# Kernel tuning notes

Hardware: AMD Instinct MI355X
Metric: run time of the kernel (lower is better)

The kernel has to match this reference:

```python
import functools
import jax
import jax.numpy as jnp
from jax import lax

D_MODEL = 2048
BATCH = 1
SEQ = 8192
DEPTH = 2
DEC_BATCH = 32
DEC_SEQ = 8
PAST_LEN = 8192

HEAD_DIM = 128
N_HEADS_TOTAL = D_MODEL // HEAD_DIM
H_M = N_HEADS_TOTAL // 2
H_A = N_HEADS_TOTAL - H_M
DK_M = HEAD_DIM // 2
DV_M = HEAD_DIM
MLSTM_CHUNK = 64
DILATIONS = ((128, 1), (512, 4), (2048, 16))
MAX_WINDOW = 2048
ATT_BLOCK = 128
ROPE_THETA = 10000.0
D_FF = 5632
CONV_W = 3
ALPHA = (2 * DEPTH) ** 0.25
BETA = (8 * DEPTH) ** -0.25
LN_EPS = 1e-5
HEAD_NORM_EPS = 1e-6
IN_SIZES = (H_M * DK_M, H_M * DK_M, H_M * DV_M, H_M * DV_M, H_M, H_M,
            H_A * HEAD_DIM, H_A * HEAD_DIM, H_A * HEAD_DIM)
D_IN = sum(IN_SIZES)


def _layer_norm(x, g, b):
    xf = x.astype(jnp.float32)
    mu = jnp.mean(xf, -1, keepdims=True)
    var = jnp.mean(jnp.square(xf - mu), -1, keepdims=True)
    y = (xf - mu) * lax.rsqrt(var + LN_EPS) * g.astype(jnp.float32) + b.astype(jnp.float32)
    return y.astype(x.dtype)


def _rope(x, pos):
    half = HEAD_DIM // 2
    inv = ROPE_THETA ** (-jnp.arange(half, dtype=jnp.float32) / half)
    ang = pos.astype(jnp.float32)[:, None] * inv[None, :]
    cos = jnp.cos(ang)[None, :, None, :]
    sin = jnp.sin(ang)[None, :, None, :]
    xf = x.astype(jnp.float32)
    x1, x2 = xf[..., :half], xf[..., half:]
    return jnp.concatenate([x1 * cos - x2 * sin, x2 * cos + x1 * sin], -1).astype(x.dtype)


def _split_cols(p):
    outs, start = [], 0
    for n in IN_SIZES:
        outs.append(p[..., start:start + n])
        start += n
    return outs


def _project_in(u, w_in, b_gate, pos):
    B, T, _ = u.shape
    f32 = jnp.float32
    qm, km, vm, om, ig, fg, qa, ka, va = _split_cols(u @ w_in)
    qm = qm.reshape(B, T, H_M, DK_M).astype(f32)
    km = km.reshape(B, T, H_M, DK_M).astype(f32) * (DK_M ** -0.5)
    vm = vm.reshape(B, T, H_M, DV_M).astype(f32)
    ig = ig.astype(f32) + b_gate[0].astype(f32)
    lf = jax.nn.log_sigmoid(fg.astype(f32) + b_gate[1].astype(f32))
    qa = _rope(qa.reshape(B, T, H_A, HEAD_DIM), pos)
    ka = _rope(ka.reshape(B, T, H_A, HEAD_DIM), pos)
    va = va.reshape(B, T, H_A, HEAD_DIM)
    return qm, km, vm, om, ig, lf, qa, ka, va


def _mlstm_chunk(carry, inp):
    C0, n0, m0 = carry
    q, k, v, ig, lf = inp
    L = q.shape[1]
    b = jnp.cumsum(lf, axis=1)
    causal = jnp.arange(L)[:, None] >= jnp.arange(L)[None, :]
    dmat = b[:, :, None] - b[:, None] + ig[:, None]
    dmat = jnp.where(causal[None, :, :, None], dmat, -jnp.inf)
    m_inter = b + m0[:, None]
    m = jnp.maximum(m_inter, dmat.max(axis=2))
    w = jnp.exp(dmat - m[:, :, None])
    g = jnp.exp(m_inter - m)
    s = jnp.einsum('bthk,bshk->btsh', q, k) * w
    num = g[..., None] * jnp.einsum('bthk,bhkv->bthv', q, C0) + jnp.einsum('btsh,bshv->bthv', s, v)
    den = g * jnp.einsum('bthk,bhk->bth', q, n0) + s.sum(2)
    h = num / jnp.maximum(jnp.abs(den), jnp.exp(-m))[..., None]
    a = b[:, -1:] - b + ig
    m_end = jnp.maximum(b[:, -1] + m0, a.max(1))
    ws = jnp.exp(a - m_end[:, None])
    g_end = jnp.exp(b[:, -1] + m0 - m_end)
    C1 = g_end[..., None, None] * C0 + jnp.einsum('bsh,bshk,bshv->bhkv', ws, k, v)
    n1 = g_end[..., None] * n0 + jnp.einsum('bsh,bshk->bhk', ws, k)
    return (C1, n1, m_end), h


def _mlstm_prompt(q, k, v, ig, lf):
    B, S = q.shape[:2]
    L = MLSTM_CHUNK
    NC = S // L

    def chunks(x):
        return jnp.moveaxis(x.reshape((B, NC, L) + x.shape[2:]), 1, 0)

    f32 = jnp.float32
    init = (jnp.zeros((B, H_M, DK_M, DV_M), f32), jnp.zeros((B, H_M, DK_M), f32), jnp.zeros((B, H_M), f32))
    state, h = lax.scan(_mlstm_chunk, init, (chunks(q), chunks(k), chunks(v), chunks(ig), chunks(lf)))
    h = jnp.moveaxis(h, 0, 1).reshape(B, S, H_M, DV_M)
    return h, state


def _dilated_branch_prompt(q, k, v, window, dil):
    B, S, H, D = q.shape
    U = S // dil
    nb = -(-U // ATT_BLOCK)
    Up = nb * ATT_BLOCK

    def sub(x):
        return jnp.transpose(x.reshape(B, U, dil, H, D), (0, 2, 1, 3, 4))

    qs = jnp.pad(sub(q), ((0, 0), (0, 0), (0, Up - U), (0, 0), (0, 0))).reshape(B, dil, nb, ATT_BLOCK, H, D)

    def kwin(x):
        xp = jnp.pad(sub(x), ((0, 0), (0, 0), (ATT_BLOCK, Up - U), (0, 0), (0, 0)))
        xp = xp.reshape(B, dil, nb + 1, ATT_BLOCK, H, D)
        return jnp.concatenate([xp[:, :, :-1], xp[:, :, 1:]], axis=3)

    ks, vs = kwin(k), kwin(v)
    s = jnp.einsum('bgnqhd,bgnkhd->bgnhqk', qs, ks)
    qi = jnp.arange(ATT_BLOCK)[:, None]
    ki = jnp.arange(2 * ATT_BLOCK)[None, :]
    dist = qi + ATT_BLOCK - ki
    key_sub = jnp.arange(nb)[:, None, None] * ATT_BLOCK - ATT_BLOCK + ki[None]
    valid = (dist >= 0) & (dist <= window // dil) & (key_sub >= 0)
    s = jnp.where(valid[:, None], s, -jnp.inf)
    m = s.max(-1)
    p = jnp.exp(s - m[..., None])
    den = p.sum(-1)
    num = jnp.einsum('bgnhqk,bgnkhd->bgnqhd', p, vs)

    def unsub(y):
        y = y.reshape((B, dil, Up) + y.shape[4:])[:, :, :U]
        y = jnp.moveaxis(y, 1, 2)
        return y.reshape((B, S) + y.shape[3:])

    return unsub(num), unsub(jnp.swapaxes(m, -1, -2)), unsub(jnp.swapaxes(den, -1, -2))


def _dilated_branch_sample(q, k_all, v_all, window, dil):
    T = q.shape[1]
    n_buf = k_all.shape[1] - T
    J = window // dil + 1
    idx = n_buf + jnp.arange(T)[:, None] - dil * jnp.arange(J)[None, :]
    valid = idx >= 0
    idxc = jnp.maximum(idx, 0)
    kg = k_all[:, idxc]
    vg = v_all[:, idxc]
    s = jnp.einsum('bthd,btjhd->bthj', q, kg)
    s = jnp.where(valid[None, :, None, :], s, -jnp.inf)
    m = s.max(-1)
    p = jnp.exp(s - m[..., None])
    den = p.sum(-1)
    num = jnp.einsum('bthj,btjhd->bthd', p, vg)
    return num, m, den


def _combine(parts):
    M = parts[0][1]
    for _, m, _ in parts[1:]:
        M = jnp.maximum(M, m)
    num, m0, den0 = parts[0]
    w0 = jnp.exp(m0 - M)
    acc_num = w0[..., None] * num
    acc_den = w0 * den0
    for num, m, den in parts[1:]:
        w = jnp.exp(m - M)
        acc_num = acc_num + w[..., None] * num
        acc_den = acc_den + w * den
    return acc_num / acc_den[..., None]


def _mixer_merge(h, om, g_head, att, w_out):
    B, T = h.shape[:2]
    hn = h * lax.rsqrt(jnp.mean(h * h, -1, keepdims=True) + HEAD_NORM_EPS) * g_head.astype(jnp.float32)
    hm = hn.reshape(B, T, H_M * DV_M) * jax.nn.sigmoid(om.astype(jnp.float32))
    cat = jnp.concatenate([hm, att.reshape(B, T, H_A * HEAD_DIM)], -1).astype(w_out.dtype)
    return cat @ w_out


def _conv_ffn(u, buf, w_up, conv_w, conv_b, w_down):
    T = u.shape[1]
    gv = u @ w_up
    g, v = gv[..., :D_FF], gv[..., D_FF:]
    gp = jnp.concatenate([buf.astype(g.dtype), g], axis=1)
    acc = gp[:, 0:T] * conv_w[0]
    for j in range(1, CONV_W):
        acc = acc + gp[:, j:j + T] * conv_w[j]
    a = jax.nn.silu(acc + conv_b) * v
    return a @ w_down, gp[:, T:]


def _prompt_core(qm, km, vm, ig, lf, qa, ka, va):
    S = qm.shape[1]
    h, (C, n, m) = _mlstm_prompt(qm, km, vm, ig, lf)
    q = qa.astype(jnp.float32) * (HEAD_DIM ** -0.5)
    k = ka.astype(jnp.float32)
    v = va.astype(jnp.float32)
    att = _combine([_dilated_branch_prompt(q, k, v, w, d) for (w, d) in DILATIONS])
    wp = min(MAX_WINDOW, S)
    return h, att, (ka[:, S - wp:], va[:, S - wp:], C, n, m)


def _sample_core(qm, km, vm, ig, lf, qa, ka, va, cache_k, cache_v, C0, n0, m0):
    f32 = jnp.float32
    (C, n, m), h = _mlstm_chunk((C0.astype(f32), n0.astype(f32), m0.astype(f32)), (qm, km, vm, ig, lf))
    q = qa.astype(f32) * (HEAD_DIM ** -0.5)
    k_all = jnp.concatenate([cache_k.astype(f32), ka.astype(f32)], axis=1)
    v_all = jnp.concatenate([cache_v.astype(f32), va.astype(f32)], axis=1)
    att = _combine([_dilated_branch_sample(q, k_all, v_all, w, d) for (w, d) in DILATIONS])
    return h, att, (ka, va, C, n, m)


def _trunk_layer(x, c, pos, core, conv_buf, w_ada, b_ada, w_in, b_gate, g_head, w_out,
                 ln1_g, ln1_b, w_up, conv_w, conv_b, w_down, ln2_g, ln2_b):
    mod = (jax.nn.silu(c) @ w_ada + b_ada)[:, None, :]
    sh1, sc1, gt1, sh2, sc2, gt2 = jnp.split(mod, 6, axis=-1)
    u = x * (1 + sc1) + sh1
    qm, km, vm, om, ig, lf, qa, ka, va = _project_in(u, w_in, b_gate, pos)
    h, att, mix_state = core(qm, km, vm, ig, lf, qa, ka, va)
    mix = _mixer_merge(h, om, g_head, att, w_out)
    x = _layer_norm(ALPHA * x + (1 + gt1) * mix, ln1_g, ln1_b)
    u2 = x * (1 + sc2) + sh2
    f, new_buf = _conv_ffn(u2, conv_buf, w_up, conv_w, conv_b, w_down)
    x = _layer_norm(ALPHA * x + (1 + gt2) * f, ln2_g, ln2_b)
    return x, mix_state, new_buf


def setup_inputs(seed: int = 0) -> dict:
    key = jax.random.key(seed)
    ks = jax.random.split(key, 32)
    f32 = jnp.float32

    def nrm(k, shape, s):
        return s * jax.random.normal(k, shape, f32)

    wb = min(MAX_WINDOW, PAST_LEN)
    b_gate = jnp.stack([nrm(ks[0], (DEPTH, H_M), 0.1),
                        jnp.linspace(3.0, 6.0, H_M, dtype=f32)[None, :] + nrm(ks[1], (DEPTH, H_M), 0.1)], axis=1)
    return {
        'x_prompt': nrm(ks[2], (BATCH, SEQ, D_MODEL), 1.0),
        'x_sample': nrm(ks[3], (DEC_BATCH, DEC_SEQ, D_MODEL), 1.0),
        'cache_k_win': nrm(ks[4], (DEPTH, DEC_BATCH, wb, H_A, HEAD_DIM), 1.0),
        'cache_v_win': nrm(ks[5], (DEPTH, DEC_BATCH, wb, H_A, HEAD_DIM), 1.0),
        'state_C': nrm(ks[6], (DEPTH, DEC_BATCH, H_M, DK_M, DV_M), 1.0),
        'state_n': nrm(ks[7], (DEPTH, DEC_BATCH, H_M, DK_M), 1.0),
        'state_m': nrm(ks[8], (DEPTH, DEC_BATCH, H_M), 1.0),
        'state_conv': nrm(ks[9], (DEPTH, DEC_BATCH, CONV_W - 1, D_FF), 1.0),
        'c_prompt': nrm(ks[10], (BATCH, D_MODEL), 1.0),
        'c_sample': nrm(ks[11], (DEC_BATCH, D_MODEL), 1.0),
# ... rest of the reference not shown
```

## Files before the change

### kernel.hip

```cpp
#include <hip/hip_runtime.h>
#include <cstdio>
#include <cstdint>
namespace pg8 {
#define PG8_LAS __attribute__((address_space(3)))
typedef unsigned short bf16_t;
typedef short bf16x8 __attribute__((ext_vector_type(8)));
typedef float f32x4 __attribute__((ext_vector_type(4)));
typedef unsigned u32x4 __attribute__((ext_vector_type(4)));
constexpr int BM = 256, BK = 64, HALF = 128, HTB = HALF * BK * 2  , STAGE_BYTES = 8 * HTB, NXCD = 8, WGM = 8;

__host__ __device__ __forceinline__ int lds_byte(int r, int c) { const int st = (r >> 4) * 2 + (c >> 5), rr = r & 15, cc = c & 31, ob = rr * 64 + cc * 2; return st * 1024 + (ob ^ (((ob >> 9) & 1) << 5)); }
__host__ __device__ __forceinline__ void stage_rc(int b, int& R, int& C) { const int st = b / 1024, sb = b % 1024, swz = sb ^ (((sb >> 9) & 1) << 5); R = (st >> 1) * 16 + swz / 64; C = (st & 1) * 32 + (swz % 64) / 2; }
__host__ __device__ __forceinline__ int perm32(int rho) { const int n = rho >> 4, i = rho & 15; return 8 * (i >> 2) + 4 * n + (i & 3); }

struct Unit { int pm, pn, ks; };
struct Gemm { const bf16_t* A; const bf16_t* Bt; int M, N, K, ld; };

struct StaticOrder {
    int nM, nN, nwg, G, c;
    __host__ __device__ void init(int M, int N, int G_, int c_) { nM = M / BM; nN = N / BM; nwg = nM * nN; G = G_; c = c_; }
    __host__ __device__ bool next(int i, Unit& u) const {
        const long L = (long)i * G + c; if (L >= nwg) return false;
        int wgid = (int)L; { const int q = nwg / NXCD, r = nwg % NXCD, xcd = wgid % NXCD, off = wgid / NXCD; wgid = (xcd < r ? xcd * (q + 1) : r * (q + 1) + (xcd - r) * q) + off; }
        const int nig = WGM * nN, gid = wgid / nig, fm = gid * WGM, gsz = (nM - fm) < WGM ? (nM - fm) : WGM;
// ... 313 lines not shown
        for (int i = tid; i < 33 * 32; i += NTHR) { const int r = i >> 5, c = i & 31; float s = 0.f;
#pragma unroll
            for (int w = 0; w < 8; ++w) s += red[(w * 33 + r) * 32 + c];
            stf(MOD + ((size_t)l * 33 + r) * NMOD + n0 + c, s + ldf(b_ada + (size_t)l * NMOD + n0 + c)); }
        __syncthreads();
    }
}
DI void load_gate_w(const float* w_in_l, LAS float* Wg, int tid) {
    for (int i = tid; i < DM * 16; i += NTHR) { const int k = i >> 4, c = i & 15; Wg[c * DM + k] = ldf(w_in_l + (size_t)k * DIN + 3072 + c); }
}
DI void gate_row(const f32x4 (&v)[8], const LAS float* Wg, const float* bgate, float* IG, float* LF, int row, int lane) {
    float p[16];
#pragma unroll
    for (int c = 0; c < 16; ++c) { float a = 0.f;
#pragma unroll
        for (int j = 0; j < 8; ++j) { const f32x4 w = *(const LAS f32x4*)(Wg + c * DM + 256 * j + 4 * lane); a += v[j].x * w.x + v[j].y * w.y + v[j].z * w.z + v[j].w * w.w; }
        p[c] = a; asm volatile("" ::: "memory"); }
    float q[8], r[4], t2[2], t1;
    { const bool hi = (lane & 32) != 0;
#pragma unroll
      for (int i = 0; i < 8; ++i) { const float keep = hi ? p[8 + i] : p[i], send = hi ? p[i] : p[8 + i]; q[i] = keep + __shfl_xor(send, 32); } }
    { const bool hi = (lane & 16) != 0;
#pragma unroll
      for (int i = 0; i < 4; ++i) { const float keep = hi ? q[4 + i] : q[i], send = hi ? q[i] : q[4 + i]; r[i] = keep + __shfl_xor(send, 16); } }
    { const bool hi = (lane & 8) != 0;
#pragma unroll
      for (int i = 0; i < 2; ++i) { const float keep = hi ? r[2 + i] : r[i], send = hi ? r[i] : r[2 + i]; t2[i] = keep + __shfl_xor(send, 8); } }
    { const bool hi = (lane & 4) != 0; const float keep = hi ? t2[1] : t2[0], send = hi ? t2[0] : t2[1]; t1 = keep + __shfl_xor(send, 4); }
    t1 += __shfl_xor(t1, 2); t1 += __shfl_xor(t1, 1);
    if ((lane & 3) == 0) { const int c = (lane >> 2) & 15;
        const float x = t1 + ldf(bgate + c);
        if (c < 8) stf(IG + (size_t)row * 8 + c, x); else stf(LF + (size_t)row * 8 + (c - 8), logsigmoidf_(x)); }
}
DI void modulate_row(const float* xrow, const float* sh, const float* sc, bf16* urow, const LAS float* Wg, const float* bgate, float* IG, float* LF, int row, int lane) {
    f32x4 u[8];
#pragma unroll
    for (int j = 0; j < 8; ++j) { const int col = 4 * lane + 256 * j; const f32x4 v = ld4(xrow + col), a = ld4(sc + col), b = ld4(sh + col);
        u[j] = v * (a + 1.f) + b; u32x2 o; o.x = pk2(u[j].x, u[j].y); o.y = pk2(u[j].z, u[j].w); st8(urow + col, o); }
    gate_row(u, Wg, bgate, IG, LF, row, lane);
}
DI void ln_row(const float* yrow, const float* slab, int nslab, const float* res, const float* gate, const float* g, const float* b, float* xo, const float* sh, const float* sc, bf16* urow,
               const LAS float* Wg, bool gates, const float* bgate, float* IG, float* LF, int row, int lane) {
    f32x4 v[8]; float s = 0.f;
    if (yrow) {
#pragma unroll
        for (int j = 0; j < 8; ++j) v[j] = ld4(yrow + 4 * lane + 256 * j);
    } else {
#pragma unroll
        for (int j = 0; j < 8; ++j) { const int col = 4 * lane + 256 * j; f32x4 a = ld4(slab + col);
            for (int q = 1; q < nslab; ++q) a += ld4(slab + (size_t)q * NSMP * DM + col);
            v[j] = ld4(res + col) * ALPHA_RES + (ld4(gate + col) + 1.f) * a; }
    }
#pragma unroll
    for (int j = 0; j < 8; ++j) s += (v[j].x + v[j].y) + (v[j].z + v[j].w);
    const float mean = wave_sum(s) * (1.f / DM); float s2 = 0.f;
#pragma unroll
    for (int j = 0; j < 8; ++j) { v[j] = v[j] - mean; s2 += (v[j].x * v[j].x + v[j].y * v[j].y) + (v[j].z * v[j].z + v[j].w * v[j].w); }
    const float rstd = 1.f / sqrtf(wave_sum(s2) * (1.f / DM) + 1e-5f);
#pragma unroll
    for (int j = 0; j < 8; ++j) { const int col = 4 * lane + 256 * j; const f32x4 gg = ld4(g + col), bb = ld4(b + col); const f32x4 o = v[j] * rstd * gg + bb; st4(xo + col, o);
        if (urow) { const f32x4 a = ld4(sc + col), c = ld4(sh + col); v[j] = o * (a + 1.f) + c; u32x2 w; w.x = pk2(v[j].x, v[j].y); w.y = pk2(v[j].z, v[j].w); st8(urow + col, w); } }
    if (gates) gate_row(v, Wg, bgate, IG, LF, row, lane);
}
#define XB_TMO      128
#define XB_XCNT(j)  (256  + 64 * (j))
#define XB_XSUB(j)  (1280 + 64 * (j))
#define XB_XGEN(j)  (2304 + 64 * (j))
#define XB_TOP      3328
#define XB_TOPGEN   3392
#define XCD_BAR_WORDS 3456
#define XB_SPIN_CAP (1u << 18)

__device__ __forceinline__ unsigned xb_ld(unsigned* p)              { return __hip_atomic_load(p, __ATOMIC_RELAXED, __HIP_MEMORY_SCOPE_AGENT); }
__device__ __forceinline__ unsigned xb_add(unsigned* p, unsigned v) { return __hip_atomic_fetch_add(p, v, __ATOMIC_RELAXED, __HIP_MEMORY_SCOPE_AGENT); }
__device__ __forceinline__ unsigned xb_xcc_id() { return (unsigned)__builtin_amdgcn_s_getreg((3 << 11) | 20) & 0xFu; }
#define XB_SPIN(cond, bar) do { unsigned _sp = 0; while (cond) { __builtin_amdgcn_s_sleep(1); \
    if ((++_sp & 255u) == 0u) { if (xb_ld(&(bar)[XB_TMO])) break; if (_sp > XB_SPIN_CAP) { atomicAdd(&(bar)[XB_TMO], 1u); break; } } } } while (0)

struct XcdBarrier {
    unsigned* bar; unsigned x;
    volatile LAS unsigned* st;
};

__device__ __forceinline__ XcdBarrier xcd_barrier_post(unsigned* bar, volatile LAS unsigned* st) {
    XcdBarrier b; b.bar = bar; b.x = xb_xcc_id(); b.st = st;
    if (threadIdx.x == 0) (void)xb_add(&bar[XB_XCNT(b.x)], 1u);
    return b;
}
__device__ __forceinline__ void xcd_barrier_complete(unsigned* bar, unsigned x, unsigned& nloc, unsigned& nx) {
    const unsigned G = gridDim.x * gridDim.y * gridDim.z;
    unsigned sum, cnt, mine, sp = 0u;
    for (;;) {
        sum = 0u; cnt = 0u; mine = 0u;
#pragma unroll
        for (unsigned j = 0; j < 16; ++j) { const unsigned c = xb_ld(&bar[XB_XCNT(j)]); sum += c; cnt += (c > 0u) ? 1u : 0u; mine = (j == x) ? c : mine; }
// ... 514 lines not shown
        const int ld = 2 * br;
#pragma unroll 5
        for (int jj = 0; jj < 65; ++jj) { const int j = 2 * jj + half; const bool ok = j <= 128; const int idx = 2048 + t - ((ok ? j : 0) << ld);
            f32x4 kv;
            if (idx >= 2048) { const u32x2 w = ld8(P + (size_t)(R0 + idx - 2048) * PW + 4096 + head * 128 + 4 * r31); kv.x = bflo(w.x); kv.y = bfhi(w.x); kv.z = bflo(w.y); kv.w = bfhi(w.y); }
            else kv = ld4(ckb + (size_t)idx * 1024);
            float s = q.x * kv.x + q.y * kv.y + q.z * kv.z + q.w * kv.w;
            s += __shfl_xor(s, 1); s += __shfl_xor(s, 2); s += __shfl_xor(s, 4); s += __shfl_xor(s, 8); s += __shfl_xor(s, 16);
            if (r31 == 0 && ok) sc[j] = s; }
        LDS_WAIT();
        float s0 = sc[lane], s1 = sc[64 + lane], s2 = (lane == 0) ? sc[128] : -INFINITY;
        const float m = wave_max(fmaxf(s0, fmaxf(s1, s2)));
        s0 = fexp2(s0 - m); s1 = fexp2(s1 - m); s2 = fexp2(s2 - m);
        const float l = wave_sum(s0 + s1 + s2);
        sc[lane] = s0; sc[64 + lane] = s1; if (lane == 0) sc[128] = s2;
        LDS_WAIT();
        f32x4 acc = {0.f, 0.f, 0.f, 0.f};
#pragma unroll 5
        for (int jj = 0; jj < 65; ++jj) { const int j = 2 * jj + half; const bool ok = j <= 128; const int idx = 2048 + t - ((ok ? j : 0) << ld);
            f32x4 vv;
            if (idx >= 2048) { const u32x2 w = ld8(P + (size_t)(R0 + idx - 2048) * PW + 5120 + head * 128 + 4 * r31); vv.x = bflo(w.x); vv.y = bfhi(w.x); vv.z = bflo(w.y); vv.w = bfhi(w.y); }
            else vv = ld4(cvb + (size_t)idx * 1024);
            const float p = ok ? sc[ok ? j : 0] : 0.f;
            acc += vv * p; }
        acc.x += __shfl_xor(acc.x, 32); acc.y += __shfl_xor(acc.y, 32); acc.z += __shfl_xor(acc.z, 32); acc.w += __shfl_xor(acc.w, 32);
        const float Mn = fmaxf(Mr, m), fa = fexp2(Mr - Mn), fb = fexp2(m - Mn);
        Ar = Ar * fa + acc * fb; Lr = Lr * fa + l * fb; Mr = Mn;
        LDS_WAIT();
    }
    if (half == 0) { const float inv = 1.f / Lr; u32x2 w; w.x = pk2(Ar.x * inv, Ar.y * inv); w.y = pk2(Ar.z * inv, Ar.w * inv);
        st8(CAT + (size_t)(R0 + t) * DM + 1024 + head * 128 + 4 * r31, w); }
}

DI void conv_task(const bf16* GV, bf16* ACT, const float* cw, const float* cb, const float* sconv, int e) {
    int row0, nrows, cg; f32x4 gm2[2], gm1[2];
    if (e < 256 * 704) { const int rc = e / 704; cg = e % 704; row0 = rc * 32; nrows = 32;
        if (rc == 0) { gm2[0] = gm2[1] = gm1[0] = gm1[1] = (f32x4){0.f, 0.f, 0.f, 0.f}; }
        else { const u32x4 a = ld16(GV + (size_t)(row0 - 2) * NUP + cg * 8), b = ld16(GV + (size_t)(row0 - 1) * NUP + cg * 8);
            gm2[0] = (f32x4){bflo(a.x), bfhi(a.x), bflo(a.y), bfhi(a.y)}; gm2[1] = (f32x4){bflo(a.z), bfhi(a.z), bflo(a.w), bfhi(a.w)};
            gm1[0] = (f32x4){bflo(b.x), bfhi(b.x), bflo(b.y), bfhi(b.y)}; gm1[1] = (f32x4){bflo(b.z), bfhi(b.z), bflo(b.w), bfhi(b.w)}; }
    } else { const int e2 = e - 256 * 704, bb = e2 / 704; cg = e2 % 704; row0 = SEQ + 8 * bb; nrows = 8;
        const float* s0 = sconv + ((size_t)bb * 2) * DFF + cg * 8;
        gm2[0] = ld4(s0); gm2[1] = ld4(s0 + 4); gm1[0] = ld4(s0 + DFF); gm1[1] = ld4(s0 + DFF + 4); }
    const int c0 = cg * 8;
    const f32x4 w0a = ld4(cw + c0), w0b = ld4(cw + c0 + 4), w1a = ld4(cw + DFF + c0), w1b = ld4(cw + DFF + c0 + 4), w2a = ld4(cw + 2 * DFF + c0), w2b = ld4(cw + 2 * DFF + c0 + 4);
    const f32x4 ba = ld4(cb + c0), bb4 = ld4(cb + c0 + 4);
    for (int r = 0; r < nrows; ++r) { const size_t ro = (size_t)(row0 + r) * NUP + c0;
        const u32x4 gw = ld16(GV + ro), vw = ld16(GV + ro + DFF);
        const f32x4 g0 = {bflo(gw.x), bfhi(gw.x), bflo(gw.y), bfhi(gw.y)}, g1 = {bflo(gw.z), bfhi(gw.z), bflo(gw.w), bfhi(gw.w)};
        const f32x4 v0 = {bflo(vw.x), bfhi(vw.x), bflo(vw.y), bfhi(vw.y)}, v1 = {bflo(vw.z), bfhi(vw.z), bflo(vw.w), bfhi(vw.w)};
        const f32x4 x0 = gm2[0] * w0a + gm1[0] * w1a + g0 * w2a + ba, x1 = gm2[1] * w0b + gm1[1] * w1b + g1 * w2b + bb4;
        u32x4 o; o.x = pk2(siluf_(x0.x) * v0.x, siluf_(x0.y) * v0.y); o.y = pk2(siluf_(x0.z) * v0.z, siluf_(x0.w) * v0.w);
        o.z = pk2(siluf_(x1.x) * v1.x, siluf_(x1.y) * v1.y); o.w = pk2(siluf_(x1.z) * v1.z, siluf_(x1.w) * v1.w);
        st16(ACT + (size_t)(row0 + r) * DFF + c0, o);
        gm2[0] = gm1[0]; gm2[1] = gm1[1]; gm1[0] = g0; gm1[1] = g1; }
}

#ifndef MK_SPLIT
#define MK_SPLIT 0
#endif
constexpr int N_PHASES = 22;
struct Args { const float* in[24]; float* out; unsigned char* ws; int ph_lo, ph_hi, li, pad; };

typedef const Args __attribute__((address_space(4)))* KArgs;
struct GOrder {
    pg8::StaticOrder so; int mode, nS, nUnits, G, c; pg8::Unit one;
    DI bool next(int i, pg8::Unit& u) const {
        if (mode == 0) return so.next(i, u);
        if (mode == 1) { const int L = i * G + c; if (L >= nUnits) return false; u.pm = 32; u.pn = L / nS; u.ks = L % nS; return true; }
        if (i) return false; u = one; return true;
    }
    DI void a_ready(const pg8::Unit&) const {}
    DI void done(const pg8::Unit&) const {}
};
DI GOrder order_static(int M, int N, int G, int c) { GOrder o; o.so.init(M, N, G, c); o.mode = 0; o.nS = 1; o.nUnits = 0; o.G = G; o.c = c; o.one = pg8::Unit{0, 0, 0}; return o; }
DI GOrder order_split(int nN, int nS, int G, int c) { GOrder o; o.so.init(256, 256, G, c); o.mode = 1; o.nS = nS; o.nUnits = nN * nS; o.G = G; o.c = c; o.one = pg8::Unit{0, 0, 0}; return o; }
DI GOrder order_one(int pm, int pn) { GOrder o; o.so.init(256, 256, 1, 0); o.mode = 2; o.nS = 1; o.nUnits = 1; o.G = 1; o.c = 0; o.one = pg8::Unit{pm, pn, 0}; return o; }
DI int dequeue(gu32* qw, volatile LAS unsigned* slot, int tid) {
    __syncthreads();
    if (tid == 0) *slot = __hip_atomic_fetch_add(qw, 1u, RLX_AGENT);
    __syncthreads();
    return (int)*slot;
}

__global__ void __launch_bounds__(NTHR, 2) mk_fwd(Args a) {
    extern __shared__ __attribute__((aligned(16))) unsigned char lds_raw[];
    LAS unsigned char* lds = (LAS unsigned char*)lds_raw;
    const unsigned ldsbase = (unsigned)(size_t)lds_raw;
    const int tid = threadIdx.x, lane = tid & 63, wave = __builtin_amdgcn_readfirstlane(tid >> 6);
    const int G = gridDim.x, bid = blockIdx.x;
    volatile LAS unsigned* MISC = (volatile LAS unsigned*)(lds + MISC_OFF);
    for (int u = tid; u < (LDS_BYTES - LDSCTL_OFF) / 4; u += NTHR) ((LAS unsigned*)(lds + LDSCTL_OFF))[u] = 0u;
    __syncthreads();
    unsigned char* const ws = a.ws; float* const out0 = a.out;
    const KArgs ka0 = (KArgs)__builtin_amdgcn_kernarg_segment_ptr();
    XcdBarrier bar = xcd_barrier_post((unsigned*)ws + CW_BAR + a.li * XCD_BAR_WORDS, MISC + 8);
    const int lo = a.ph_lo, hi = a.ph_hi;
#ifndef MK_MASK
#define MK_MASK 0xFFFFFFFFu
#endif
#ifndef MK_DBL
#define MK_DBL 0u
#endif
#ifndef MK_C
#define MK_C 15
#endif
#define RUN(k) (lo <= (k) && (k) < hi)
#define EN(j) ((MK_MASK >> (j)) & 1u)
#define REPS(j) (((MK_DBL >> (j)) & 1u) ? 2 : 1)
#define SEAM(k) do { if (RUN(k) && RUN((k) + 1)) xcd_barrier(bar); } while (0)
#define PH() int ln = lane, td = tid; unsigned char* wsl = ws; float* out = out0; KArgs ka = ka0; asm volatile("" : "+v"(ln), "+v"(td), "+s"(wsl), "+s"(out), "+s"(ka)); \
             const int gw = bid * NWAVES + wave, ngw = G * NWAVES, gt = bid * NTHR + td, ngt = G * NTHR; (void)ln; (void)td; (void)gw; (void)ngw; (void)gt; (void)ngt; (void)out; (void)ka
#define W_(T, off) ((T*)(wsl + (off)))
#define IN_(k) (ka->in[k])
#define QW_(q) ((gu32*)wsl + CW_Q + 64 * (q))
#define PHQ() ln = lane; td = tid; wsl = ws; out = out0; ka = ka0; asm volatile("" : "+v"(ln), "+v"(td), "+s"(wsl), "+s"(out), "+s"(ka))

    if (EN(0) && RUN(0)) for (int rep_ = 0; rep_ < REPS(0); ++rep_) {
        { PH(); p0_mod(IN_(8), IN_(9), IN_(10), IN_(11), W_(float, WS_MOD), lds, bid, G, td, wave, ln); }
        { PH(); p0_rope(W_(float, WS_ROPE), W_(float, WS_ROPE) + 8200 * 64, gt, ngt); }
        { PH(); p0_weights(IN_(12), IN_(15), IN_(18), IN_(21), wsl, lds, gw, ngw, wave, ln); }
        __syncthreads();
    }
    SEAM(0);
    if (EN(1) && RUN(1)) for (int rep_ = 0; rep_ < REPS(1); ++rep_) { PH(); const float* xp = IN_(0); const float* xs = IN_(1);
        load_gate_w(IN_(12), (LAS float*)lds, td); __syncthreads();
        for (int row = gw; row < MR; row += ngw) { const float* x = row < SEQ ? xp + (size_t)row * DM : xs + (size_t)(row - SEQ) * DM; const float* mr = W_(float, WS_MOD) + (size_t)mod_row(row) * NMOD;
            modulate_row(x, mr, mr + DM, W_(bf16, WS_U) + (size_t)row * DM, (const LAS float*)lds, IN_(13), W_(float, WS_IG), W_(float, WS_LF), row, ln); }
        __syncthreads();
    }
    SEAM(1);
    for (int l = 0; l < 2; ++l) {
        const int pb = 2 + 10 * l;
        if (EN(2) && RUN(pb + 0)) for (int rep_ = 0; rep_ < REPS(2); ++rep_) { PH();
            pg8::Gemm g{W_(bf16, WS_U), W_(bf16, WS_WIN) + (size_t)l * NINP * DM, SEQ, NINP, DM, DM}; const GOrder S = order_static(SEQ, NINP, G, bid);
            EpiIn E{wsl, out, l};
            pg8::gemm_phase<EpiIn, GOrder, true, true>(lds, g, S, E);
        }
        SEAM(pb + 0);
        if (EN(3) && RUN(pb + 1)) for (int rep_ = 0; rep_ < REPS(3); ++rep_) { PH();
            for (;;) { const int it = dequeue(QW_(4 * l + 2 * rep_), MISC + 16, td); PHQ();
                if (it < 24) { pg8::Gemm g{W_(bf16, WS_U), W_(bf16, WS_WIN) + (size_t)l * NINP * DM, MR, NINP, DM, DM}; const GOrder S = order_one(32, it); EpiIn E{wsl, out, l};
                    pg8::gemm_phase<EpiIn, GOrder, true, true>(lds, g, S, E); }
                else if (it < 24 + 768) attn_prompt_unit(W_(bf16, WS_P), W_(bf16, WS_OPART), W_(float, WS_ML), it - 24, lds, ldsbase, wave, ln);
                else if (it < 24 + 768 + NUNIT / 2) mlstm_m1_item(W_(bf16, WS_P), W_(float, WS_IG), W_(float, WS_LF), W_(float, WS_SCAL), W_(float, WS_DCT), it - (24 + 768), lds, ldsbase, wave, ln);
                else break; }
            __syncthreads();
        }
        SEAM(pb + 1);
        if (EN(4) && RUN(pb + 2)) for (int rep_ = 0; rep_ < REPS(4); ++rep_) { PH();
            for (;;) { const int it = dequeue(QW_(4 * l + 2 * rep_ + 1), MISC + 16, td); PHQ();
                if (it < 129) { if (MK_C & 1) mlstm_m2(W_(float, WS_SCAL), W_(float, WS_DCT), W_(bf16, WS_CST), W_(float, WS_MST), out + O_CP + (size_t)l * 65536, out + O_NP + (size_t)l * 512, out + O_MP + (size_t)l * 8, it * NTHR + td); }
                else if (it < 129 + 256) { const int u = it - 129, b = u >> 3, hd = u & 7;
#ifdef MK_SA_V1
                    sample_attn_unit_v1(W_(bf16, WS_P), IN_(2) + (size_t)l * 32 * 2048 * 1024, IN_(3) + (size_t)l * 32 * 2048 * 1024, W_(bf16, WS_CAT), b, hd, lds, wave, ln); }
#else
                    if (MK_C & 2) sample_attn_unit(W_(bf16, WS_P), IN_(2) + (size_t)l * 32 * 2048 * 1024, IN_(3) + (size_t)l * 32 * 2048 * 1024, W_(bf16, WS_CAT), b, hd, lds, ldsbase, td, wave, ln); }
#endif
                else if (it < 129 + 512) { const int u = it - (129 + 256), b = u >> 3, hd = u & 7; const size_t so = ((size_t)(l * 32 + b) * 8 + hd);
                    if (MK_C & 4) sample_mlstm_unit(W_(bf16, WS_P), W_(float, WS_IG), W_(float, WS_LF), IN_(4) + so * 8192, IN_(5) + so * 64, IN_(6) + so, IN_(14) + l * 1024, W_(bf16, WS_CAT), out + O_CS + so * 8192, out + O_NS + so * 64, out + O_MS + so, b, hd, lds, td, wave, ln); }
                else if (it < 129 + 512 + 256) { const int ch = it - (129 + 512); if (MK_C & 8) for (int e = ch * 4096 + td; e < (ch + 1) * 4096; e += NTHR) attn_combine(W_(bf16, WS_OPART), W_(float, WS_ML), W_(bf16, WS_CAT), e); }
                else break; }
            __syncthreads();
        }
        SEAM(pb + 2);
        if (EN(5) && RUN(pb + 3)) for (int rep_ = 0; rep_ < REPS(5); ++rep_) { PH(); for (int it = bid; it < NUNIT / 4; it += G) mlstm_m3_item(W_(bf16, WS_P), W_(float, WS_SCAL), W_(bf16, WS_CST), W_(float, WS_MST), IN_(14) + l * 1024, W_(bf16, WS_CAT), it, lds, ldsbase, wave, ln); }
        SEAM(pb + 3);
        if (EN(6) && RUN(pb + 4)) for (int rep_ = 0; rep_ < REPS(6); ++rep_) { PH();
            EpiRes E{W_(float, WS_Y), l == 0 ? IN_(0) : W_(float, WS_XR), W_(float, WS_MOD) + (size_t)l * 33 * NMOD + 2 * DM, W_(float, WS_SLAB)};
#pragma nounroll
            for (int pass = 0; pass < 2; ++pass) {
                pg8::Gemm g{W_(bf16, WS_CAT), W_(bf16, WS_WOUT) + (size_t)l * DM * DM, MR, DM, pass ? 512 : DM, DM};
                const GOrder S = pass ? order_split(8, 4, G, bid) : order_static(SEQ, DM, G, bid);
                pg8::gemm_phase<EpiRes, GOrder, true, true>(lds, g, S, E); }
        }
        SEAM(pb + 4);
        if (EN(7) && RUN(pb + 5)) for (int rep_ = 0; rep_ < REPS(7); ++rep_) { PH(); const float* lg = IN_(16) + l * DM; const float* lb = IN_(17) + l * DM; const float* xs = l == 0 ? IN_(1) : W_(float, WS_XR) + (size_t)SEQ * DM;
            for (int row = gw; row < MR; row += ngw) { const float* mr = W_(float, WS_MOD) + ((size_t)l * 33 + mod_row(row)) * NMOD; const bool smp = row >= SEQ;
                ln_row(smp ? (const float*)nullptr : W_(float, WS_Y) + (size_t)row * DM, W_(float, WS_SLAB) + (size_t)(row - SEQ) * DM, 4, xs + (size_t)(row - SEQ) * DM, mr + 2 * DM,
                       lg, lb, W_(float, WS_XA) + (size_t)row * DM, mr + 3 * DM, mr + 4 * DM, W_(bf16, WS_U) + (size_t)row * DM, (const LAS float*)lds, false, nullptr, nullptr, nullptr, row, ln); }
        }
        SEAM(pb + 5);
        if (EN(8) && RUN(pb + 6)) for (int rep_ = 0; rep_ < REPS(8); ++rep_) { PH();
            pg8::Gemm g{W_(bf16, WS_U), W_(bf16, WS_WUP) + (size_t)l * NUP * DM, MR, NUP, DM, DM}; const GOrder S = order_static(MR, NUP, G, bid);
            EpiUp E{W_(bf16, WS_GV), out + O_BP + (size_t)l * 2 * DFF, out + O_BS + (size_t)l * 32 * 2 * DFF};
            pg8::gemm_phase<EpiUp, GOrder, true, true>(lds, g, S, E);
        }
        SEAM(pb + 6);
        if (EN(9) && RUN(pb + 7)) for (int rep_ = 0; rep_ < REPS(9); ++rep_) { PH(); const float* cw = IN_(19) + (size_t)l * 3 * DFF; const float* cb = IN_(20) + (size_t)l * DFF; const float* sc = IN_(7) + (size_t)l * 32 * 2 * DFF;
            for (int e = gt; e < (256 + 32) * 704; e += ngt) conv_task(W_(bf16, WS_GV), W_(bf16, WS_ACT), cw, cb, sc, e); }
        SEAM(pb + 7);
        if (EN(10) && RUN(pb + 8)) for (int rep_ = 0; rep_ < REPS(10); ++rep_) { PH();
            EpiRes E{W_(float, WS_Y), W_(float, WS_XA), W_(float, WS_MOD) + (size_t)l * 33 * NMOD + 5 * DM, W_(float, WS_SLAB)};
#pragma nounroll
            for (int pass = 0; pass < 2; ++pass) {
                pg8::Gemm g{W_(bf16, WS_ACT), W_(bf16, WS_WDN) + (size_t)l * DM * DFF, MR, DM, pass ? 512 : DFF, DFF};
                const GOrder S = pass ? order_split(8, 11, G, bid) : order_static(SEQ, DM, G, bid);
                pg8::gemm_phase<EpiRes, GOrder, true, true>(lds, g, S, E); }
        }
        SEAM(pb + 8);
        if (EN(11) && RUN(pb + 9)) for (int rep_ = 0; rep_ < REPS(11); ++rep_) { PH(); const float* lg = IN_(22) + l * DM; const float* lb = IN_(23) + l * DM; float* xo = l == 0 ? W_(float, WS_XR) : out + O_XP;
            if (l == 0) { load_gate_w(IN_(12) + (size_t)DM * DIN, (LAS float*)lds, td); __syncthreads(); }
            for (int row = gw; row < MR; row += ngw) { const float* mr = W_(float, WS_MOD) + (size_t)(33 + mod_row(row)) * NMOD;
                const float* mr0 = W_(float, WS_MOD) + ((size_t)l * 33 + mod_row(row)) * NMOD; const bool smp = row >= SEQ;
                ln_row(smp ? (const float*)nullptr : W_(float, WS_Y) + (size_t)row * DM, W_(float, WS_SLAB) + (size_t)(row - SEQ) * DM, 11, W_(float, WS_XA) + (size_t)row * DM, mr0 + 5 * DM,
                       lg, lb, xo + (size_t)row * DM, mr, mr + DM, l == 0 ? W_(bf16, WS_U) + (size_t)row * DM : (bf16*)nullptr, (const LAS float*)lds, l == 0, IN_(13) + 16, W_(float, WS_IG), W_(float, WS_LF), row, ln); }
            __syncthreads();
        }
        SEAM(pb + 9);
    }
#undef RUN
#undef SEAM
}

extern "C" void kernel_launch(void* const* d_in, const int* in_sizes, int n_in, void* d_out, int out_size, void* d_ws, size_t ws_size, hipStream_t stream) {
    static int grid = 0;
    if (grid == 0) {
        if (n_in != 24 || out_size != (int)O_END || ws_size < WS_END) { fprintf(stderr, "kernel_launch: unexpected shapes: n_in %d out %d ws %zu (need %zu)\n", n_in, out_size, ws_size, (size_t)WS_END); grid = -1; return; }
        int dev = 0, cus = 0, per_cu = 0;
        if (hipGetDevice(&dev) != hipSuccess || hipDeviceGetAttribute(&cus, hipDeviceAttributeMultiprocessorCount, dev) != hipSuccess) { fprintf(stderr, "kernel_launch: device query failed\n"); grid = -1; return; }
        if (hipFuncSetAttribute((const void*)mk_fwd, hipFuncAttributeMaxDynamicSharedMemorySize, LDS_BYTES) != hipSuccess) { fprintf(stderr, "kernel_launch: hipFuncSetAttribute failed\n"); grid = -1; return; }
        if (hipOccupancyMaxActiveBlocksPerMultiprocessor(&per_cu, (const void*)mk_fwd, NTHR, LDS_BYTES) != hipSuccess || per_cu < 1) fprintf(stderr, "kernel_launch: note: occupancy query reports %d blocks per CU\n", per_cu);
        (void)hipGetLastError();
        grid = cus;
    }
    if (grid < 0) return;
    (void)in_sizes;
    if (hipMemsetAsync((char*)d_ws + WS_CTL, 0, CTL_ZERO_BYTES, stream) != hipSuccess) { fprintf(stderr, "kernel_launch: memset failed\n"); return; }
    Args a{};
    for (int i = 0; i < 24; ++i) a.in[i] = (const float*)d_in[i];
    a.out = (float*)d_out; a.ws = (unsigned char*)d_ws; a.pad = 0;
#if MK_SPLIT
    for (int p = 0; p < N_PHASES; ++p) { a.ph_lo = p; a.ph_hi = p + 1; a.li = p; hipLaunchKernelGGL(mk_fwd, dim3(grid), dim3(NTHR), LDS_BYTES, stream, a); }
#else
    a.ph_lo = 0; a.ph_hi = N_PHASES; a.li = 0;
    hipLaunchKernelGGL(mk_fwd, dim3(grid), dim3(NTHR), LDS_BYTES, stream, a);
#endif
    const hipError_t le = hipPeekAtLastError();
    if (le != hipSuccess) fprintf(stderr, "kernel_launch: launch failed: %s\n", hipGetErrorName(le));
// ... 2 lines not shown
```

Measured before the change: 2.958 ms.

## Prefetch next row in row-wise modulate/LN phases and batch conv loads

The row-wise modulate and LayerNorm phases are split into separate load and finish steps. The modulate phase and the first LN phase now prefetch the next prompt row into registers while the current row is processed, so global load latency overlaps with compute. The depthwise conv task now covers 64 rows instead of 32 and issues eight rows of loads at once before computing. This raises register pressure, and a debug macro (MK_DBLC) is added that can repeat decode-phase units for timing.

After: 2.864 ms. 3.2% less time.

```diff
diff --git a/kernel.hip b/kernel.hip
--- a/kernel.hip
+++ b/kernel.hip
@@ -369,25 +369,19 @@
         const float x = t1 + ldf(bgate + c);
         if (c < 8) stf(IG + (size_t)row * 8 + c, x); else stf(LF + (size_t)row * 8 + (c - 8), logsigmoidf_(x)); }
 }
-DI void modulate_row(const float* xrow, const float* sh, const float* sc, bf16* urow, const LAS float* Wg, const float* bgate, float* IG, float* LF, int row, int lane) {
-    f32x4 u[8];
-#pragma unroll
-    for (int j = 0; j < 8; ++j) { const int col = 4 * lane + 256 * j; const f32x4 v = ld4(xrow + col), a = ld4(sc + col), b = ld4(sh + col);
-        u[j] = v * (a + 1.f) + b; u32x2 o; o.x = pk2(u[j].x, u[j].y); o.y = pk2(u[j].z, u[j].w); st8(urow + col, o); }
-    gate_row(u, Wg, bgate, IG, LF, row, lane);
-}
-DI void ln_row(const float* yrow, const float* slab, int nslab, const float* res, const float* gate, const float* g, const float* b, float* xo, const float* sh, const float* sc, bf16* urow,
+DI void row_load(const float* p, f32x4 (&v)[8], int lane) {
+#pragma unroll
+    for (int j = 0; j < 8; ++j) v[j] = ld4(p + 4 * lane + 256 * j);
+}
+DI void modulate_fin(f32x4 (&v)[8], const float* sh, const float* sc, bf16* urow, const LAS float* Wg, const float* bgate, float* IG, float* LF, int row, int lane) {
+#pragma unroll
+    for (int j = 0; j < 8; ++j) { const int col = 4 * lane + 256 * j; const f32x4 a = ld4(sc + col), b = ld4(sh + col);
+        v[j] = v[j] * (a + 1.f) + b; u32x2 o; o.x = pk2(v[j].x, v[j].y); o.y = pk2(v[j].z, v[j].w); st8(urow + col, o); }
+    gate_row(v, Wg, bgate, IG, LF, row, lane);
+}
+DI void ln_fin(f32x4 (&v)[8], const float* g, const float* b, float* xo, const float* sh, const float* sc, bf16* urow,
                const LAS float* Wg, bool gates, const float* bgate, float* IG, float* LF, int row, int lane) {
-    f32x4 v[8]; float s = 0.f;
-    if (yrow) {
-#pragma unroll
-        for (int j = 0; j < 8; ++j) v[j] = ld4(yrow + 4 * lane + 256 * j);
-    } else {
-#pragma unroll
-        for (int j = 0; j < 8; ++j) { const int col = 4 * lane + 256 * j; f32x4 a = ld4(slab + col);
-            for (int q = 1; q < nslab; ++q) a += ld4(slab + (size_t)q * NSMP * DM + col);
-            v[j] = ld4(res + col) * ALPHA_RES + (ld4(gate + col) + 1.f) * a; }
-    }
+    float s = 0.f;
 #pragma unroll
     for (int j = 0; j < 8; ++j) s += (v[j].x + v[j].y) + (v[j].z + v[j].w);
     const float mean = wave_sum(s) * (1.f / DM); float s2 = 0.f;
@@ -398,6 +392,12 @@
     for (int j = 0; j < 8; ++j) { const int col = 4 * lane + 256 * j; const f32x4 gg = ld4(g + col), bb = ld4(b + col); const f32x4 o = v[j] * rstd * gg + bb; st4(xo + col, o);
         if (urow) { const f32x4 a = ld4(sc + col), c = ld4(sh + col); v[j] = o * (a + 1.f) + c; u32x2 w; w.x = pk2(v[j].x, v[j].y); w.y = pk2(v[j].z, v[j].w); st8(urow + col, w); } }
     if (gates) gate_row(v, Wg, bgate, IG, LF, row, lane);
+}
+DI void slab_row_load(const float* slab, int nslab, const float* res, const float* gate, f32x4 (&v)[8], int lane) {
+#pragma unroll
+    for (int j = 0; j < 8; ++j) { const int col = 4 * lane + 256 * j; f32x4 a = ld4(slab + col);
+        for (int q = 1; q < nslab; ++q) a += ld4(slab + (size_t)q * NSMP * DM + col);
+        v[j] = ld4(res + col) * ALPHA_RES + (ld4(gate + col) + 1.f) * a; }
 }
 #define XB_TMO      128
 #define XB_XCNT(j)  (256  + 64 * (j))
@@ -978,28 +978,34 @@
         st8(CAT + (size_t)(R0 + t) * DM + 1024 + head * 128 + 4 * r31, w); }
 }
 
+DI f32x4 bf4lo(u32x4 w) { return (f32x4){bflo(w.x), bfhi(w.x), bflo(w.y), bfhi(w.y)}; }
+DI f32x4 bf4hi(u32x4 w) { return (f32x4){bflo(w.z), bfhi(w.z), bflo(w.w), bfhi(w.w)}; }
+constexpr int CONV_ROWS = 64, CONV_PT = (SEQ / CONV_ROWS) * 704, CONV_TASKS = CONV_PT + 32 * 704;
 DI void conv_task(const bf16* GV, bf16* ACT, const float* cw, const float* cb, const float* sconv, int e) {
-    int row0, nrows, cg; f32x4 gm2[2], gm1[2];
-    if (e < 256 * 704) { const int rc = e / 704; cg = e % 704; row0 = rc * 32; nrows = 32;
+    int row0, nb, cg; f32x4 gm2[2], gm1[2];
+    if (e < CONV_PT) { const int rc = e / 704; cg = e % 704; row0 = rc * CONV_ROWS; nb = CONV_ROWS / 8;
         if (rc == 0) { gm2[0] = gm2[1] = gm1[0] = gm1[1] = (f32x4){0.f, 0.f, 0.f, 0.f}; }
         else { const u32x4 a = ld16(GV + (size_t)(row0 - 2) * NUP + cg * 8), b = ld16(GV + (size_t)(row0 - 1) * NUP + cg * 8);
-            gm2[0] = (f32x4){bflo(a.x), bfhi(a.x), bflo(a.y), bfhi(a.y)}; gm2[1] = (f32x4){bflo(a.z), bfhi(a.z), bflo(a.w), bfhi(a.w)};
-            gm1[0] = (f32x4){bflo(b.x), bfhi(b.x), bflo(b.y), bfhi(b.y)}; gm1[1] = (f32x4){bflo(b.z), bfhi(b.z), bflo(b.w), bfhi(b.w)}; }
-    } else { const int e2 = e - 256 * 704, bb = e2 / 704; cg = e2 % 704; row0 = SEQ + 8 * bb; nrows = 8;
+            gm2[0] = bf4lo(a); gm2[1] = bf4hi(a); gm1[0] = bf4lo(b); gm1[1] = bf4hi(b); }
+    } else { const int e2 = e - CONV_PT, bb = e2 / 704; cg = e2 % 704; row0 = SEQ + 8 * bb; nb = 1;
         const float* s0 = sconv + ((size_t)bb * 2) * DFF + cg * 8;
         gm2[0] = ld4(s0); gm2[1] = ld4(s0 + 4); gm1[0] = ld4(s0 + DFF); gm1[1] = ld4(s0 + DFF + 4); }
     const int c0 = cg * 8;
     const f32x4 w0a = ld4(cw + c0), w0b = ld4(cw + c0 + 4), w1a = ld4(cw + DFF + c0), w1b = ld4(cw + DFF + c0 + 4), w2a = ld4(cw + 2 * DFF + c0), w2b = ld4(cw + 2 * DFF + c0 + 4);
     const f32x4 ba = ld4(cb + c0), bb4 = ld4(cb + c0 + 4);
-    for (int r = 0; r < nrows; ++r) { const size_t ro = (size_t)(row0 + r) * NUP + c0;
-        const u32x4 gw = ld16(GV + ro), vw = ld16(GV + ro + DFF);
-        const f32x4 g0 = {bflo(gw.x), bfhi(gw.x), bflo(gw.y), bfhi(gw.y)}, g1 = {bflo(gw.z), bfhi(gw.z), bflo(gw.w), bfhi(gw.w)};
-        const f32x4 v0 = {bflo(vw.x), bfhi(vw.x), bflo(vw.y), bfhi(vw.y)}, v1 = {bflo(vw.z), bfhi(vw.z), bflo(vw.w), bfhi(vw.w)};
-        const f32x4 x0 = gm2[0] * w0a + gm1[0] * w1a + g0 * w2a + ba, x1 = gm2[1] * w0b + gm1[1] * w1b + g1 * w2b + bb4;
-        u32x4 o; o.x = pk2(siluf_(x0.x) * v0.x, siluf_(x0.y) * v0.y); o.y = pk2(siluf_(x0.z) * v0.z, siluf_(x0.w) * v0.w);
-        o.z = pk2(siluf_(x1.x) * v1.x, siluf_(x1.y) * v1.y); o.w = pk2(siluf_(x1.z) * v1.z, siluf_(x1.w) * v1.w);
-        st16(ACT + (size_t)(row0 + r) * DFF + c0, o);
-        gm2[0] = gm1[0]; gm2[1] = gm1[1]; gm1[0] = g0; gm1[1] = g1; }
+    for (int b8 = 0; b8 < nb; ++b8) {
+        u32x4 gw[8], vw[8];
+#pragma unroll
+        for (int r = 0; r < 8; ++r) { const size_t ro = (size_t)(row0 + 8 * b8 + r) * NUP + c0; gw[r] = ld16(GV + ro); vw[r] = ld16(GV + ro + DFF); }
+#pragma unroll
+        for (int r = 0; r < 8; ++r) {
+            const f32x4 g0 = bf4lo(gw[r]), g1 = bf4hi(gw[r]), v0 = bf4lo(vw[r]), v1 = bf4hi(vw[r]);
+            const f32x4 x0 = gm2[0] * w0a + gm1[0] * w1a + g0 * w2a + ba, x1 = gm2[1] * w0b + gm1[1] * w1b + g1 * w2b + bb4;
+            u32x4 o; o.x = pk2(siluf_(x0.x) * v0.x, siluf_(x0.y) * v0.y); o.y = pk2(siluf_(x0.z) * v0.z, siluf_(x0.w) * v0.w);
+            o.z = pk2(siluf_(x1.x) * v1.x, siluf_(x1.y) * v1.y); o.w = pk2(siluf_(x1.z) * v1.z, siluf_(x1.w) * v1.w);
+            st16(ACT + (size_t)(row0 + 8 * b8 + r) * DFF + c0, o);
+            gm2[0] = gm1[0]; gm2[1] = gm1[1]; gm1[0] = g0; gm1[1] = g1; }
+    }
 }
 
 #ifndef MK_SPLIT
@@ -1051,6 +1057,10 @@
 #ifndef MK_C
 #define MK_C 15
 #endif
+#ifndef MK_DBLC
+#define MK_DBLC 0
+#endif
+#define RPC(j) (((MK_DBLC >> (j)) & 1) ? 2 : 1)
 #define RUN(k) (lo <= (k) && (k) < hi)
 #define EN(j) ((MK_MASK >> (j)) & 1u)
 #define REPS(j) (((MK_DBL >> (j)) & 1u) ? 2 : 1)
@@ -1071,8 +1081,15 @@
     SEAM(0);
     if (EN(1) && RUN(1)) for (int rep_ = 0; rep_ < REPS(1); ++rep_) { PH(); const float* xp = IN_(0); const float* xs = IN_(1);
         load_gate_w(IN_(12), (LAS float*)lds, td); __syncthreads();
-        for (int row = gw; row < MR; row += ngw) { const float* x = row < SEQ ? xp + (size_t)row * DM : xs + (size_t)(row - SEQ) * DM; const float* mr = W_(float, WS_MOD) + (size_t)mod_row(row) * NMOD;
-            modulate_row(x, mr, mr + DM, W_(bf16, WS_U) + (size_t)row * DM, (const LAS float*)lds, IN_(13), W_(float, WS_IG), W_(float, WS_LF), row, ln); }
+        { f32x4 cur[8], nxt[8]; const float* mr = W_(float, WS_MOD);
+          row_load(xp + (size_t)(gw < SEQ ? gw : 0) * DM, cur, ln);
+          for (int row = gw; row < SEQ; row += ngw) { const int nr = row + ngw; row_load(xp + (size_t)(nr < SEQ ? nr : row) * DM, nxt, ln);
+              int lq = ln; asm volatile("" : "+v"(lq));
+              modulate_fin(cur, mr, mr + DM, W_(bf16, WS_U) + (size_t)row * DM, (const LAS float*)lds, IN_(13), W_(float, WS_IG), W_(float, WS_LF), row, lq);
+#pragma unroll
+              for (int j = 0; j < 8; ++j) cur[j] = nxt[j]; }
+          for (int row = SEQ + gw; row < MR; row += ngw) { const float* ms = W_(float, WS_MOD) + (size_t)mod_row(row) * NMOD; row_load(xs + (size_t)(row - SEQ) * DM, cur, ln);
+              modulate_fin(cur, ms, ms + DM, W_(bf16, WS_U) + (size_t)row * DM, (const LAS float*)lds, IN_(13), W_(float, WS_IG), W_(float, WS_LF), row, ln); } }
         __syncthreads();
     }
     SEAM(1);
@@ -1096,16 +1113,16 @@
         SEAM(pb + 1);
         if (EN(4) && RUN(pb + 2)) for (int rep_ = 0; rep_ < REPS(4); ++rep_) { PH();
             for (;;) { const int it = dequeue(QW_(4 * l + 2 * rep_ + 1), MISC + 16, td); PHQ();
-                if (it < 129) { if (MK_C & 1) mlstm_m2(W_(float, WS_SCAL), W_(float, WS_DCT), W_(bf16, WS_CST), W_(float, WS_MST), out + O_CP + (size_t)l * 65536, out + O_NP + (size_t)l * 512, out + O_MP + (size_t)l * 8, it * NTHR + td); }
+                if (it < 129) { for (int r2 = 0; r2 < RPC(0); ++r2) mlstm_m2(W_(float, WS_SCAL), W_(float, WS_DCT), W_(bf16, WS_CST), W_(float, WS_MST), out + O_CP + (size_t)l * 65536, out + O_NP + (size_t)l * 512, out + O_MP + (size_t)l * 8, it * NTHR + td); }
                 else if (it < 129 + 256) { const int u = it - 129, b = u >> 3, hd = u & 7;
 #ifdef MK_SA_V1
                     sample_attn_unit_v1(W_(bf16, WS_P), IN_(2) + (size_t)l * 32 * 2048 * 1024, IN_(3) + (size_t)l * 32 * 2048 * 1024, W_(bf16, WS_CAT), b, hd, lds, wave, ln); }
 #else
-                    if (MK_C & 2) sample_attn_unit(W_(bf16, WS_P), IN_(2) + (size_t)l * 32 * 2048 * 1024, IN_(3) + (size_t)l * 32 * 2048 * 1024, W_(bf16, WS_CAT), b, hd, lds, ldsbase, td, wave, ln); }
+                    for (int r2 = 0; r2 < RPC(1); ++r2) sample_attn_unit(W_(bf16, WS_P), IN_(2) + (size_t)l * 32 * 2048 * 1024, IN_(3) + (size_t)l * 32 * 2048 * 1024, W_(bf16, WS_CAT), b, hd, lds, ldsbase, td, wave, ln); }
 #endif
                 else if (it < 129 + 512) { const int u = it - (129 + 256), b = u >> 3, hd = u & 7; const size_t so = ((size_t)(l * 32 + b) * 8 + hd);
-                    if (MK_C & 4) sample_mlstm_unit(W_(bf16, WS_P), W_(float, WS_IG), W_(float, WS_LF), IN_(4) + so * 8192, IN_(5) + so * 64, IN_(6) + so, IN_(14) + l * 1024, W_(bf16, WS_CAT), out + O_CS + so * 8192, out + O_NS + so * 64, out + O_MS + so, b, hd, lds, td, wave, ln); }
-                else if (it < 129 + 512 + 256) { const int ch = it - (129 + 512); if (MK_C & 8) for (int e = ch * 4096 + td; e < (ch + 1) * 4096; e += NTHR) attn_combine(W_(bf16, WS_OPART), W_(float, WS_ML), W_(bf16, WS_CAT), e); }
+                    for (int r2 = 0; r2 < RPC(2); ++r2) sample_mlstm_unit(W_(bf16, WS_P), W_(float, WS_IG), W_(float, WS_LF), IN_(4) + so * 8192, IN_(5) + so * 64, IN_(6) + so, IN_(14) + l * 1024, W_(bf16, WS_CAT), out + O_CS + so * 8192, out + O_NS + so * 64, out + O_MS + so, b, hd, lds, td, wave, ln); }
+                else if (it < 129 + 512 + 256) { const int ch = it - (129 + 512); for (int r2 = 0; r2 < RPC(3); ++r2) for (int e = ch * 4096 + td; e < (ch + 1) * 4096; e += NTHR) attn_combine(W_(bf16, WS_OPART), W_(float, WS_ML), W_(bf16, WS_CAT), e); }
                 else break; }
             __syncthreads();
         }
@@ -1122,9 +1139,16 @@
         }
         SEAM(pb + 4);
         if (EN(7) && RUN(pb + 5)) for (int rep_ = 0; rep_ < REPS(7); ++rep_) { PH(); const float* lg = IN_(16) + l * DM; const float* lb = IN_(17) + l * DM; const float* xs = l == 0 ? IN_(1) : W_(float, WS_XR) + (size_t)SEQ * DM;
-            for (int row = gw; row < MR; row += ngw) { const float* mr = W_(float, WS_MOD) + ((size_t)l * 33 + mod_row(row)) * NMOD; const bool smp = row >= SEQ;
-                ln_row(smp ? (const float*)nullptr : W_(float, WS_Y) + (size_t)row * DM, W_(float, WS_SLAB) + (size_t)(row - SEQ) * DM, 4, xs + (size_t)(row - SEQ) * DM, mr + 2 * DM,
-                       lg, lb, W_(float, WS_XA) + (size_t)row * DM, mr + 3 * DM, mr + 4 * DM, W_(bf16, WS_U) + (size_t)row * DM, (const LAS float*)lds, false, nullptr, nullptr, nullptr, row, ln); }
+            { f32x4 cur[8], nxt[8]; const float* mr = W_(float, WS_MOD) + (size_t)l * 33 * NMOD;
+              row_load(W_(float, WS_Y) + (size_t)(gw < SEQ ? gw : 0) * DM, cur, ln);
+              for (int row = gw; row < SEQ; row += ngw) { const int nr = row + ngw; row_load(W_(float, WS_Y) + (size_t)(nr < SEQ ? nr : row) * DM, nxt, ln);
+                  int lq = ln; asm volatile("" : "+v"(lq));
+                  ln_fin(cur, lg, lb, W_(float, WS_XA) + (size_t)row * DM, mr + 3 * DM, mr + 4 * DM, W_(bf16, WS_U) + (size_t)row * DM, (const LAS float*)lds, false, nullptr, nullptr, nullptr, row, lq);
+#pragma unroll
+                  for (int j = 0; j < 8; ++j) cur[j] = nxt[j]; }
+              for (int row = SEQ + gw; row < MR; row += ngw) { const float* ms = W_(float, WS_MOD) + ((size_t)l * 33 + mod_row(row)) * NMOD;
+                  slab_row_load(W_(float, WS_SLAB) + (size_t)(row - SEQ) * DM, 4, xs + (size_t)(row - SEQ) * DM, ms + 2 * DM, cur, ln);
+                  ln_fin(cur, lg, lb, W_(float, WS_XA) + (size_t)row * DM, ms + 3 * DM, ms + 4 * DM, W_(bf16, WS_U) + (size_t)row * DM, (const LAS float*)lds, false, nullptr, nullptr, nullptr, row, ln); } }
         }
         SEAM(pb + 5);
         if (EN(8) && RUN(pb + 6)) for (int rep_ = 0; rep_ < REPS(8); ++rep_) { PH();
@@ -1134,7 +1158,7 @@
         }
         SEAM(pb + 6);
         if (EN(9) && RUN(pb + 7)) for (int rep_ = 0; rep_ < REPS(9); ++rep_) { PH(); const float* cw = IN_(19) + (size_t)l * 3 * DFF; const float* cb = IN_(20) + (size_t)l * DFF; const float* sc = IN_(7) + (size_t)l * 32 * 2 * DFF;
-            for (int e = gt; e < (256 + 32) * 704; e += ngt) conv_task(W_(bf16, WS_GV), W_(bf16, WS_ACT), cw, cb, sc, e); }
+            for (int e = gt; e < CONV_TASKS; e += ngt) conv_task(W_(bf16, WS_GV), W_(bf16, WS_ACT), cw, cb, sc, e); }
         SEAM(pb + 7);
         if (EN(10) && RUN(pb + 8)) for (int rep_ = 0; rep_ < REPS(10); ++rep_) { PH();
             EpiRes E{W_(float, WS_Y), W_(float, WS_XA), W_(float, WS_MOD) + (size_t)l * 33 * NMOD + 5 * DM, W_(float, WS_SLAB)};
@@ -1147,10 +1171,13 @@
         SEAM(pb + 8);
         if (EN(11) && RUN(pb + 9)) for (int rep_ = 0; rep_ < REPS(11); ++rep_) { PH(); const float* lg = IN_(22) + l * DM; const float* lb = IN_(23) + l * DM; float* xo = l == 0 ? W_(float, WS_XR) : out + O_XP;
             if (l == 0) { load_gate_w(IN_(12) + (size_t)DM * DIN, (LAS float*)lds, td); __syncthreads(); }
-            for (int row = gw; row < MR; row += ngw) { const float* mr = W_(float, WS_MOD) + (size_t)(33 + mod_row(row)) * NMOD;
-                const float* mr0 = W_(float, WS_MOD) + ((size_t)l * 33 + mod_row(row)) * NMOD; const bool smp = row >= SEQ;
-                ln_row(smp ? (const float*)nullptr : W_(float, WS_Y) + (size_t)row * DM, W_(float, WS_SLAB) + (size_t)(row - SEQ) * DM, 11, W_(float, WS_XA) + (size_t)row * DM, mr0 + 5 * DM,
-                       lg, lb, xo + (size_t)row * DM, mr, mr + DM, l == 0 ? W_(bf16, WS_U) + (size_t)row * DM : (bf16*)nullptr, (const LAS float*)lds, l == 0, IN_(13) + 16, W_(float, WS_IG), W_(float, WS_LF), row, ln); }
+            { f32x4 cur[8]; const float* mr = W_(float, WS_MOD) + (size_t)33 * NMOD;
+              bf16* const Ub = l == 0 ? W_(bf16, WS_U) : (bf16*)nullptr;
+              for (int row = gw; row < SEQ; row += ngw) { int lq = ln; asm volatile("" : "+v"(lq)); row_load(W_(float, WS_Y) + (size_t)row * DM, cur, lq);
+                  ln_fin(cur, lg, lb, xo + (size_t)row * DM, mr, mr + DM, Ub ? Ub + (size_t)row * DM : Ub, (const LAS float*)lds, l == 0, IN_(13) + 16, W_(float, WS_IG), W_(float, WS_LF), row, lq); }
+              for (int row = SEQ + gw; row < MR; row += ngw) { const float* ms = W_(float, WS_MOD) + (size_t)(33 + mod_row(row)) * NMOD; const float* ms0 = W_(float, WS_MOD) + ((size_t)l * 33 + mod_row(row)) * NMOD;
+                  slab_row_load(W_(float, WS_SLAB) + (size_t)(row - SEQ) * DM, 11, W_(float, WS_XA) + (size_t)row * DM, ms0 + 5 * DM, cur, ln);
+                  ln_fin(cur, lg, lb, xo + (size_t)row * DM, ms, ms + DM, Ub ? Ub + (size_t)row * DM : Ub, (const LAS float*)lds, l == 0, IN_(13) + 16, W_(float, WS_IG), W_(float, WS_LF), row, ln); } }
             __syncthreads();
         }
         SEAM(pb + 9);
```
